# Kernel tuning notes

Measured on AMD Instinct MI355X. Metric: run time of the kernel, lower is better.

## Reference

```python
import jax, jax.numpy as jnp
from jax import lax

D_MODEL = 1024
BATCH = 8
SEQ = 2048
DEPTH = 2
DEC_BATCH = 128
DEC_SEQ = 1
PAST_LEN = 16384

D_POOL = D_MODEL // 2
POOL_WINDOWS = (2, 4, 8, 16)
POOL_GROUPS = len(POOL_WINDOWS)
POOL_GW = D_POOL // POOL_GROUPS
POOL_STATE = max(POOL_WINDOWS) - 1
D_RNN = D_MODEL
RNN_HEADS = 8
RNN_HD = D_RNN // RNN_HEADS
CONV_WIDTH = 4
LRU_C = 8.0
D_CHUNK = D_MODEL // 2
CHUNK = 128
CHUNK_GROUPS = 4
CHUNK_GW = D_CHUNK // CHUNK_GROUPS
N_BRANCH = 3
D_FF = 3 * D_MODEL
FFN_CONV = 3
EPS = 1e-6
IN_COLS = D_POOL + 2 * D_RNN + 2 * D_CHUNK + N_BRANCH * D_MODEL
IN_SPLITS = (D_POOL, D_POOL + D_RNN, D_POOL + 2 * D_RNN, D_POOL + 2 * D_RNN + 2 * D_CHUNK)


def rmsnorm(x, g):
    xf = x.astype(jnp.float32)
    y = xf * lax.rsqrt(jnp.mean(xf * xf, axis=-1, keepdims=True) + EPS)
    return (y * g.astype(jnp.float32)).astype(x.dtype)


def causal_dwconv(x_ext, w, b):
    c = x_ext.shape[-1]
    y = lax.conv_general_dilated(x_ext, w[:, None, :].astype(x_ext.dtype), window_strides=(1,),
                                 padding='VALID', dimension_numbers=('NWC', 'WIO', 'NWC'),
                                 feature_group_count=c)
    return y + b


def multiscale_pool(a_ext, pos, pool_w, pool_scale):
    bn, length, _ = a_ext.shape
    t = length - POOL_STATE
    af = a_ext.astype(jnp.float32)
    cs = jnp.concatenate([jnp.zeros((bn, 1, D_POOL), jnp.float32), jnp.cumsum(af, axis=1)], axis=1)
    hi = cs[:, POOL_STATE + 1:]
    lo = jnp.concatenate([cs[:, POOL_STATE + 1 - w: POOL_STATE + 1 - w + t, g * POOL_GW:(g + 1) * POOL_GW]
                          for g, w in enumerate(POOL_WINDOWS)], axis=-1)
    win = jnp.repeat(jnp.array(POOL_WINDOWS, jnp.int32), POOL_GW)
    cnt = jnp.minimum(pos[:, None] + 1, win[None, :]).astype(jnp.float32)
    d = (hi - lo) / cnt - af[:, POOL_STATE:]
    d = d.reshape(bn, t, POOL_GROUPS, POOL_GW)
    y = jnp.einsum('btgi,gij->btgj', d, pool_w.astype(jnp.float32)).reshape(bn, t, D_POOL)
    return (y * pool_scale.astype(jnp.float32)).astype(a_ext.dtype)


def block_diag(x, w, b):
    xh = x.reshape(*x.shape[:-1], RNN_HEADS, RNN_HD)
    return jnp.einsum('bthi,hij->bthj', xh, w).reshape(x.shape) + b


def _lin_combine(left, right):
    a_l, b_l = left
    a_r, b_r = right
    return a_l * a_r, a_r * b_l + b_r


def rg_lru(xc, h0, wa, ba, wx, bx, lam):
    r = jax.nn.sigmoid(block_diag(xc, wa, ba).astype(jnp.float32))
    i = jax.nn.sigmoid(block_diag(xc, wx, bx).astype(jnp.float32))
    log_a = -LRU_C * r * jax.nn.softplus(-lam.astype(jnp.float32))
    a = jnp.exp(log_a)
    b = jnp.sqrt(-jnp.expm1(2.0 * log_a)) * (i * xc.astype(jnp.float32))
    b = b.at[:, 0].add(a[:, 0] * h0.astype(jnp.float32))
    _, h = lax.associative_scan(_lin_combine, (a, b), axis=1)
    return h.astype(xc.dtype), h[:, -1].astype(xc.dtype)


def chunk_mlp(uv, vnorm_g, ws, bs):
    u, v = jnp.split(uv, 2, axis=-1)
    v = rmsnorm(v, vnorm_g)
    bn, t, _ = v.shape
    n_chunks = -(-t // CHUNK)
    tp = n_chunks * CHUNK
    vp = jnp.pad(v, ((0, 0), (0, tp - t), (0, 0))).reshape(bn, n_chunks, CHUNK, CHUNK_GROUPS, CHUNK_GW)
    mask = jnp.tril(jnp.ones((CHUNK, CHUNK), dtype=bool))
    ws_c = jnp.where(mask[None], ws, 0)
    mix = jnp.einsum('gij,bcjgd->bcigd', ws_c, vp) + jnp.swapaxes(bs, 0, 1)[:, :, None]
    mix = mix.reshape(bn, tp, D_CHUNK)[:, :t]
    return u * mix, v


def conv_ffn(xn, prefix, wg, wu, cw, cb, wd):
    g_pre = xn @ wg
    ext = jnp.concatenate([prefix.astype(g_pre.dtype), g_pre], axis=1)
    h = jax.nn.gelu(causal_dwconv(ext, cw, cb)) * (xn @ wu)
    return h @ wd, ext[:, -(FFN_CONV - 1):]


def decoder_layer(x, pos, pool_prefix, rconv_prefix, h0, ffn_prefix, lp):
    xn = rmsnorm(x, lp['norm1_g'])
    z = xn @ lp['w_in']
    a_in, b_x, b_gate, c_uv, gates = jnp.split(z, IN_SPLITS, axis=-1)
    a_ext = jnp.concatenate([pool_prefix.astype(a_in.dtype), a_in], axis=1)
    ya = multiscale_pool(a_ext, pos, lp['pool_w'], lp['pool_scale'])
    b_ext = jnp.concatenate([rconv_prefix.astype(b_x.dtype), b_x], axis=1)
    bc = causal_dwconv(b_ext, lp['rnn_conv_w'], lp['rnn_conv_b'])
    h, h_last = rg_lru(bc, h0, lp['lru_wa'], lp['lru_ba'], lp['lru_wx'], lp['lru_bx'], lp['lru_lambda'])
    yb = jax.nn.gelu(b_gate) * h
    yc, v_rows = chunk_mlp(jax.nn.gelu(c_uv), lp['chunk_vnorm_g'], lp['chunk_ws'], lp['chunk_bs'])
    ga, gb, gc = jnp.split(jax.nn.sigmoid(gates), N_BRANCH, axis=-1)
    merged = ga * (ya @ lp['w_pa']) + gb * (yb @ lp['w_pb']) + gc * (yc @ lp['w_pc'])
    x = x + merged @ lp['w_o']
    f, ffn_state = conv_ffn(rmsnorm(x, lp['norm2_g']), ffn_prefix, lp['ffn_wg'], lp['ffn_wu'],
                            lp['ffn_conv_w'], lp['ffn_conv_b'], lp['ffn_wd'])
    x = x + f
    return x, a_ext[:, -POOL_STATE:], b_ext[:, -(CONV_WIDTH - 1):], h_last, ffn_state, v_rows


def setup_inputs(seed: int = 0) -> dict:
    key = jax.random.key(seed)
    ks = jax.random.split(key, 40)
    f32 = jnp.float32

    def nrm(k, shape, scale):
        return jax.random.normal(k, shape, f32) * scale

    u = jax.random.uniform(ks[16], (DEPTH, D_RNN), f32, minval=0.9, maxval=0.999)
    s = u ** (1.0 / LRU_C)
    lam = jnp.log(s) - jnp.log1p(-s)
    return {
        'x_prompt': nrm(ks[0], (BATCH, SEQ, D_MODEL), 1.0),
        'x_sample': nrm(ks[1], (DEC_BATCH, DEC_SEQ, D_MODEL), 1.0),
        'state_pool': nrm(ks[2], (DEPTH, DEC_BATCH, POOL_STATE, D_POOL), 1.0),
        'state_rnn_conv': nrm(ks[3], (DEPTH, DEC_BATCH, CONV_WIDTH - 1, D_RNN), 1.0),
        'state_rnn_h': nrm(ks[4], (DEPTH, DEC_BATCH, D_RNN), 0.5),
        'state_ffn_conv': nrm(ks[5], (DEPTH, DEC_BATCH, FFN_CONV - 1, D_FF), 1.0),
        'norm1_g': 1.0 + nrm(ks[6], (DEPTH, D_MODEL), 0.05),
        'w_in': nrm(ks[7], (DEPTH, D_MODEL, IN_COLS), D_MODEL ** -0.5),
        'pool_w': nrm(ks[8], (DEPTH, POOL_GROUPS, POOL_GW, POOL_GW), POOL_GW ** -0.5),
        'pool_scale': 1.0 + nrm(ks[9], (DEPTH, D_POOL), 0.05),
        'rnn_conv_w': nrm(ks[10], (DEPTH, CONV_WIDTH, D_RNN), CONV_WIDTH ** -0.5),
        'rnn_conv_b': nrm(ks[11], (DEPTH, D_RNN), 0.01),
        'lru_wa': nrm(ks[12], (DEPTH, RNN_HEADS, RNN_HD, RNN_HD), RNN_HD ** -0.5),
        'lru_ba': nrm(ks[13], (DEPTH, D_RNN), 0.01),
        'lru_wx': nrm(ks[14], (DEPTH, RNN_HEADS, RNN_HD, RNN_HD), RNN_HD ** -0.5),
        'lru_bx': nrm(ks[15], (DEPTH, D_RNN), 0.01),
        'lru_lambda': lam,
        'chunk_vnorm_g': 1.0 + nrm(ks[17], (DEPTH, D_CHUNK), 0.05),
        'chunk_ws': nrm(ks[18], (DEPTH, CHUNK_GROUPS, CHUNK, CHUNK), CHUNK ** -0.5),
        'chunk_bs': 1.0 + nrm(ks[19], (DEPTH, CHUNK_GROUPS, CHUNK), 0.01),
        'w_pa': nrm(ks[20], (DEPTH, D_POOL, D_MODEL), D_POOL ** -0.5),
        'w_pb': nrm(ks[21], (DEPTH, D_RNN, D_MODEL), D_RNN ** -0.5),
        'w_pc': nrm(ks[22], (DEPTH, D_CHUNK, D_MODEL), D_CHUNK ** -0.5),
        'w_o': nrm(ks[23], (DEPTH, D_MODEL, D_MODEL), D_MODEL ** -0.5),
        'norm2_g': 1.0 + nrm(ks[24], (DEPTH, D_MODEL), 0.05),
        'ffn_wg': nrm(ks[25], (DEPTH, D_MODEL, D_FF), D_MODEL ** -0.5),
        'ffn_wu': nrm(ks[26], (DEPTH, D_MODEL, D_FF), D_MODEL ** -0.5),
        'ffn_conv_w': nrm(ks[27], (DEPTH, FFN_CONV, D_FF), FFN_CONV ** -0.5),
        'ffn_conv_b': nrm(ks[28], (DEPTH, D_FF), 0.01),
        'ffn_wd': nrm(ks[29], (DEPTH, D_FF, D_MODEL), D_FF ** -0.5),
        'final_norm_g': 1.0 + nrm(ks[30], (D_MODEL,), 0.05),
    }


def reference(x_prompt, x_sample, state_pool, state_rnn_conv, state_rnn_h, state_ffn_conv,
              norm1_g, w_in, pool_w, pool_scale, rnn_conv_w, rnn_conv_b, lru_wa, lru_ba, lru_wx, lru_bx,
              lru_lambda, chunk_vnorm_g, chunk_ws, chunk_bs, w_pa, w_pb, w_pc, w_o, norm2_g,
              ffn_wg, ffn_wu, ffn_conv_w, ffn_conv_b, ffn_wd, final_norm_g):
    bp, tp = x_prompt.shape[0], x_prompt.shape[1]
    ts = x_sample.shape[1]
    pos_p = jnp.arange(tp, dtype=jnp.int32)
    pos_s = PAST_LEN + jnp.arange(ts, dtype=jnp.int32)
    dt = x_prompt.dtype
    xp, xs = x_prompt, x_sample
    pool_p, pool_s, rc_p, rc_s, h_p, h_s, ff_p, ff_s, cv_s = [], [], [], [], [], [], [], [], []
    for l in range(DEPTH):
        lp = {'norm1_g': norm1_g[l], 'w_in': w_in[l], 'pool_w': pool_w[l], 'pool_scale': pool_scale[l],
              'rnn_conv_w': rnn_conv_w[l], 'rnn_conv_b': rnn_conv_b[l], 'lru_wa': lru_wa[l],
              'lru_ba': lru_ba[l], 'lru_wx': lru_wx[l], 'lru_bx': lru_bx[l], 'lru_lambda': lru_lambda[l],
              'chunk_vnorm_g': chunk_vnorm_g[l], 'chunk_ws': chunk_ws[l], 'chunk_bs': chunk_bs[l],
              'w_pa': w_pa[l], 'w_pb': w_pb[l], 'w_pc': w_pc[l], 'w_o': w_o[l], 'norm2_g': norm2_g[l],
              'ffn_wg': ffn_wg[l], 'ffn_wu': ffn_wu[l], 'ffn_conv_w': ffn_conv_w[l],
              'ffn_conv_b': ffn_conv_b[l], 'ffn_wd': ffn_wd[l]}
        xp, a1, b1, c1, d1, _ = decoder_layer(
            xp, pos_p, jnp.zeros((bp, POOL_STATE, D_POOL), dt), jnp.zeros((bp, CONV_WIDTH - 1, D_RNN), dt),
            jnp.zeros((bp, D_RNN), dt), jnp.zeros((bp, FFN_CONV - 1, D_FF), dt), lp)
        xs, a2, b2, c2, d2, v2 = decoder_layer(
            xs, pos_s, state_pool[l], state_rnn_conv[l], state_rnn_h[l], state_ffn_conv[l], lp)
        pool_p.append(a1); pool_s.append(a2)
        rc_p.append(b1); rc_s.append(b2)
        h_p.append(c1); h_s.append(c2)
        ff_p.append(d1); ff_s.append(d2)
        cv_s.append(v2)
    y_prompt = rmsnorm(xp, final_norm_g)
    y_sample = rmsnorm(xs, final_norm_g)
    return (y_prompt, y_sample,
            jnp.stack(pool_p), jnp.stack(pool_s),
            jnp.stack(rc_p), jnp.stack(rc_s),
            jnp.stack(h_p), jnp.stack(h_s),
            jnp.stack(ff_p), jnp.stack(ff_s),
            jnp.stack(cv_s))
```

## Files before the change

### kernel.hip

```cpp
#include <hip/hip_runtime.h>
#include <hip/hip_cooperative_groups.h>
#include <cstdio>
#include <cstdint>
namespace cg = cooperative_groups;

#define LAS __attribute__((address_space(3)))
typedef unsigned short bf16_t;
typedef short bf16x8 __attribute__((ext_vector_type(8)));
typedef float f32x4 __attribute__((ext_vector_type(4)));
typedef float f32x2 __attribute__((ext_vector_type(2)));
typedef unsigned u32x4 __attribute__((ext_vector_type(4)));
typedef unsigned u32x2 __attribute__((ext_vector_type(2)));

constexpr int DM = 1024, NB = 8, SEQ = 2048, MPR = NB * SEQ, NS = 128, MROWS = MPR + NS, MPAD = 16640, NTM = MPAD / 256;
constexpr int DPOOL = 512, DRNN = 1024, DCH = 512, DFF = 3072, INCOLS = 6656, ZC = 3584;
constexpr int NLAYER = 2, PH_PER_LAYER = 13, NPH = NLAYER * PH_PER_LAYER + 1;
constexpr size_t O_Y = 0;
constexpr size_t O_POOL_P = (size_t)MROWS * DM;
constexpr size_t O_POOL_S = O_POOL_P + (size_t)2 * NB * 15 * DPOOL;
constexpr size_t O_RC_P = O_POOL_S + (size_t)2 * NS * 15 * DPOOL;
constexpr size_t O_RC_S = O_RC_P + (size_t)2 * NB * 3 * DRNN;
constexpr size_t O_H_P = O_RC_S + (size_t)2 * NS * 3 * DRNN;
constexpr size_t O_H_S = O_H_P + (size_t)2 * NB * DRNN;
constexpr size_t O_FF_P = O_H_S + (size_t)2 * NS * DRNN;
// ... 123 lines not shown
#pragma unroll 1
        for (int t = 0; t < nt; t += 2) {
            const bool last = (t == nt - 2);
            const char* a1 = cA + (size_t)(t + 1) * kstep;
            const char* a2 = last ? nA : cA + (size_t)(t + 2) * kstep; const char* b2 = last ? nB : cB + (size_t)(t + 2) * kstep;
            const char* a3 = a2 + kstep; const char* b3 = b2 + kstep;
            PG8_LDB(B0, 0, 0); PG8_LDB(B1, 0, 1); PG8_SCHED; PG8_LDA(At, 0, 0); PG8_STAGE(PG8_SA(1, 1), a1 + hstepA, voffA);
            PG8_WAIT_V(8); PG8_WAIT_L(0); PG8_BAR; PG8_MMA(0, 0, At, B0); PG8_MMA(0, 1, At, B1); PG8_BAR; PG8_SCHED;
            PG8_LDA(At, 0, 1); PG8_STAGE(PG8_SB(0, 0), b2, voffB); PG8_STAGE(PG8_SB(0, 1), b2 + hstepB, voffB); PG8_STAGE(PG8_SA(0, 0), a2, voffA);
            PG8_WAIT_V(8); PG8_WAIT_L(0); PG8_BAR; PG8_MMA(1, 0, At, B0); PG8_MMA(1, 1, At, B1); PG8_BAR; PG8_SCHED;
            PG8_LDB(B0, 1, 0); PG8_LDB(B1, 1, 1); PG8_SCHED; PG8_LDA(At, 1, 0); PG8_STAGE(PG8_SA(0, 1), a2 + hstepA, voffA);
            PG8_WAIT_V(8); PG8_WAIT_L(0); PG8_BAR; PG8_MMA(0, 0, At, B0); PG8_MMA(0, 1, At, B1); PG8_BAR; PG8_SCHED;
            PG8_LDA(At, 1, 1); PG8_STAGE(PG8_SB(1, 0), b3, voffB); PG8_STAGE(PG8_SB(1, 1), b3 + hstepB, voffB); PG8_STAGE(PG8_SA(1, 0), a3, voffA);
            PG8_WAIT_V(8); PG8_WAIT_L(0); PG8_BAR; PG8_MMA(1, 0, At, B0); PG8_MMA(1, 1, At, B1); PG8_BAR; PG8_SCHED;
        }
        if (wr == 0) PG8_BAR;
        { int fr2 = fr, fq2 = fq; asm volatile("" : "+v"(fr2), "+v"(fq2));
          E(acc, cur, wr, wc, fr2, fq2); }
        if (!has_next) break;
#pragma unroll
        for (int a = 0; a < 2; ++a)
#pragma unroll
            for (int b = 0; b < 2; ++b)
#pragma unroll
                for (int m = 0; m < 4; ++m)
#pragma unroll
                    for (int n = 0; n < 2; ++n) acc[a][b][m][n] = (f32x4){0.f, 0.f, 0.f, 0.f};
        cur = nxt; cA = nA; cB = nB; ++ui;
        if (wr == 1) PG8_BAR;
    }
    PG8_WAIT_V(0);
    PG8_BAR;
#undef PG8_SA
#undef PG8_SB
#undef PG8_STAGE
#undef PG8_LDA
#undef PG8_LDB
#undef PG8_MMA
#undef PG8_WAIT_V
#undef PG8_WAIT_L
#undef PG8_BAR
#undef PG8_SCHED
}
}
using pg8::Unit;

#define EPI_ARGS const f32x4 (&acc)[2][2][4][2], const Unit& u, int wr, int wc, int fr, int fq
struct EpiZ {
    static constexpr bool PERM = true;
    bf16_t* Z; float* out; int l;
    __device__ __forceinline__ void operator()(EPI_ARGS) const {
        const int pn = u.pn; bf16_t* base; int ld, ct; bool act;
        if (pn < 2) { base = Z; ld = 512; ct = pn * 256; act = false; }
        else if (pn < 6) { base = Z + UE; ld = 1024; ct = (pn - 2) * 256; act = false; }
        else if (pn < 10) { base = Z + 3 * UE; ld = 1024; ct = (pn - 6) * 256; act = true; }
        else if (pn < 12) { base = Z + 5 * UE; ld = 512; ct = (pn - 10) * 256; act = true; }
        else { base = Z + 6 * UE; ld = 512; ct = (pn - 12) * 256; act = true; }
        const bool st = (pn < 6) && (((u.pm & 7) == 7) || u.pm == 64);
#pragma unroll
        for (int ai = 0; ai < 2; ++ai)
#pragma unroll
            for (int m = 0; m < 4; ++m) {
                const int row = u.pm * 256 + ai * 128 + wr * 64 + m * 16 + fr;
#pragma unroll
                for (int bj = 0; bj < 2; ++bj) {
                    f32x4 v0 = acc[ai][bj][m][0], v1 = acc[ai][bj][m][1];
                    const int c = ct + bj * 128 + wc * 32 + 8 * fq;
                    if (st) {
                        float* o = nullptr;
                        if (row < MPR) { const int t = row & 2047, b = row >> 11;
                            if (pn < 2) { if (t >= 2033) o = out + O_POOL_P + ((size_t)(l * NB + b) * 15 + (t - 2033)) * DPOOL + c; }
                            else { if (t >= 2045) o = out + O_RC_P + ((size_t)(l * NB + b) * 3 + (t - 2045)) * DRNN + c; } }
                        else if (row < MROWS) { const int s = row - MPR;
                            if (pn < 2) o = out + O_POOL_S + ((size_t)(l * NS + s) * 15 + 14) * DPOOL + c;
                            else o = out + O_RC_S + ((size_t)(l * NS + s) * 3 + 2) * DRNN + c; }
                        if (o) { *(f32x4*)o = v0; *(f32x4*)(o + 4) = v1; }
                    }
                    if (act) { v0 = gelu4(v0); v1 = gelu4(v1); }
                    *(u32x4*)(base + (size_t)row * ld + c) = pack8(v0, v1);
                    asm volatile("" ::: "memory");
                }
            }
    }
};
struct EpiRI {
    static constexpr bool PERM = true;
    const bf16_t* BC; bf16_t* LA; bf16_t* BV; const float* ba; const float* bx; const float* sp;
    __device__ __forceinline__ void operator()(EPI_ARGS) const {
        const int ch = u.pn * 128 + wc * 32 + 8 * fq;
#pragma unroll
        for (int n = 0; n < 2; ++n) {
            const f32x4 ba0 = *(const f32x4*)(ba + ch + 4 * n), bx0 = *(const f32x4*)(bx + ch + 4 * n), sp0 = *(const f32x4*)(sp + ch + 4 * n);
#pragma unroll
            for (int ai = 0; ai < 2; ++ai)
#pragma unroll
                for (int m = 0; m < 4; ++m) {
                    const int row = u.pm * 256 + ai * 128 + wr * 64 + m * 16 + fr;
                    const u32x2 xw = *(const u32x2*)(BC + (size_t)row * DRNN + ch + 4 * n);
                    const f32x4 xc = (f32x4){bf_lo(xw.x), bf_hi(xw.x), bf_lo(xw.y), bf_hi(xw.y)};
                    const f32x4 r0 = sigm4(acc[ai][0][m][n] + ba0), i0 = sigm4(acc[ai][1][m][n] + bx0);
                    const f32x4 la0 = r0 * sp0; f32x4 b0;
#pragma unroll
                    for (int j = 0; j < 4; ++j) { const float x = -2.f * la0[j];
                        const float em = x < 0.03f ? x * (1.f - x * (0.5f - x * (0.16666667f - x * 0.041666668f))) : 1.f - __expf(-x);
                        b0[j] = __builtin_sqrtf(em) * i0[j] * xc[j]; }
                    u32x2 wl, wb; wl.x = pk2(la0[0], la0[1]); wl.y = pk2(la0[2], la0[3]); wb.x = pk2(b0[0], b0[1]); wb.y = pk2(b0[2], b0[3]);
                    *(u32x2*)(LA + (size_t)row * DRNN + ch + 4 * n) = wl;
                    *(u32x2*)(BV + (size_t)row * DRNN + ch + 4 * n) = wb;
                    asm volatile("" ::: "memory");
                }
        }
    }
};
struct EpiG {
    static constexpr bool PERM = true;
    bf16_t* G;
    __device__ __forceinline__ void operator()(EPI_ARGS) const {
#pragma unroll
        for (int ai = 0; ai < 2; ++ai)
#pragma unroll
            for (int m = 0; m < 4; ++m) {
                const int row = u.pm * 256 + ai * 128 + wr * 64 + m * 16 + fr;
#pragma unroll
                for (int bj = 0; bj < 2; ++bj) {
                    const int c = u.pn * 256 + bj * 128 + wc * 32 + 8 * fq;
                    *(u32x4*)(G + (size_t)row * 3072 + c) = pack8(sigm4(acc[ai][bj][m][0]), sigm4(acc[ai][bj][m][1]));
                    asm volatile("" ::: "memory");
                }
            }
    }
};
struct EpiP {
    static constexpr bool PERM = true;
    bf16_t* G; int goff;
    __device__ __forceinline__ void operator()(EPI_ARGS) const {
#pragma unroll
        for (int ai = 0; ai < 2; ++ai)
#pragma unroll
            for (int m = 0; m < 4; ++m) {
                const int row = u.pm * 256 + ai * 128 + wr * 64 + m * 16 + fr;
#pragma unroll
                for (int bj = 0; bj < 2; ++bj) {
                    const int c = goff + u.pn * 256 + bj * 128 + wc * 32 + 8 * fq;
                    u32x4* p = (u32x4*)(G + (size_t)row * 3072 + c);
                    const F8 gt = unpack8(*p);
                    *p = pack8(gt.a * acc[ai][bj][m][0], gt.b * acc[ai][bj][m][1]);
                    asm volatile("" ::: "memory");
                }
            }
    }
};
struct EpiX {
    static constexpr bool PERM = false;
    const float* xin_p; const float* xin_s; float* xout;
    __device__ __forceinline__ void operator()(EPI_ARGS) const {
#pragma unroll
        for (int ai = 0; ai < 2; ++ai)
#pragma unroll
            for (int m = 0; m < 4; ++m) {
                const int row = u.pm * 256 + ai * 128 + wr * 64 + m * 16 + fr;
                if (row < MROWS) {
                    const float* src = row < MPR ? xin_p + (size_t)row * DM : xin_s + (size_t)(row - MPR) * DM;
                    float* dst = xout + (size_t)row * DM;
#pragma unroll
                    for (int bj = 0; bj < 2; ++bj)
#pragma unroll
                        for (int n = 0; n < 2; ++n) {
                            const int c = u.pn * 256 + bj * 128 + wc * 32 + 16 * n + 4 * fq;
                            *(f32x4*)(dst + c) = *(const f32x4*)(src + c) + acc[ai][bj][m][n];
                        }
                    asm volatile("" ::: "memory");
                }
            }
    }
};
struct EpiGpre {
    static constexpr bool PERM = true;
    bf16_t* GP; float* out; int l;
    __device__ __forceinline__ void operator()(EPI_ARGS) const {
        const bool st = ((u.pm & 7) == 7) || u.pm == 64;
#pragma unroll
        for (int ai = 0; ai < 2; ++ai)
#pragma unroll
            for (int m = 0; m < 4; ++m) {
                const int row = u.pm * 256 + ai * 128 + wr * 64 + m * 16 + fr;
#pragma unroll
                for (int bj = 0; bj < 2; ++bj) {
                    const f32x4 v0 = acc[ai][bj][m][0], v1 = acc[ai][bj][m][1];
                    const int c = u.pn * 256 + bj * 128 + wc * 32 + 8 * fq;
                    if (st) {
                        float* o = nullptr;
                        if (row < MPR) { const int t = row & 2047, b = row >> 11; if (t >= 2046) o = out + O_FF_P + ((size_t)(l * NB + b) * 2 + (t - 2046)) * DFF + c; }
                        else if (row < MROWS) { const int s = row - MPR; o = out + O_FF_S + ((size_t)(l * NS + s) * 2 + 1) * DFF + c; }
                        if (o) { *(f32x4*)o = v0; *(f32x4*)(o + 4) = v1; }
                    }
                    *(u32x4*)(GP + (size_t)row * 3072 + c) = pack8(v0, v1);
                    asm volatile("" ::: "memory");
                }
            }
    }
};
struct EpiH {
    static constexpr bool PERM = true;
    const bf16_t* GP; bf16_t* H; const float* cw; const float* cb; const float* st;
    __device__ __forceinline__ void operator()(EPI_ARGS) const {
#pragma unroll
        for (int bj = 0; bj < 2; ++bj) {
            const int c = u.pn * 256 + bj * 128 + wc * 32 + 8 * fq;
            const f32x4 w00 = *(const f32x4*)(cw + c), w01 = *(const f32x4*)(cw + c + 4);
            const f32x4 w10 = *(const f32x4*)(cw + DFF + c), w11 = *(const f32x4*)(cw + DFF + c + 4);
            const f32x4 w20 = *(const f32x4*)(cw + 2 * DFF + c), w21 = *(const f32x4*)(cw + 2 * DFF + c + 4);
            const f32x4 cb0 = *(const f32x4*)(cb + c), cb1 = *(const f32x4*)(cb + c + 4);
#pragma unroll
            for (int ai = 0; ai < 2; ++ai)
#pragma unroll
                for (int m = 0; m < 4; ++m) {
                    const int row = u.pm * 256 + ai * 128 + wr * 64 + m * 16 + fr;
                    const F8 g0 = unpack8(*(const u32x4*)(GP + (size_t)row * 3072 + c));
                    f32x4 s0 = cb0 + w20 * g0.a, s1 = cb1 + w21 * g0.b;
                    if (row < MPR) { const int t = row & 2047;
                        if (t >= 1) { const F8 g1 = unpack8(*(const u32x4*)(GP + (size_t)(row - 1) * 3072 + c)); s0 += w10 * g1.a; s1 += w11 * g1.b; }
                        if (t >= 2) { const F8 g2 = unpack8(*(const u32x4*)(GP + (size_t)(row - 2) * 3072 + c)); s0 += w00 * g2.a; s1 += w01 * g2.b; } }
                    else if (row < MROWS) { const float* sp = st + (size_t)(row - MPR) * 2 * DFF + c;
                        s0 += w00 * *(const f32x4*)sp + w10 * *(const f32x4*)(sp + DFF); s1 += w01 * *(const f32x4*)(sp + 4) + w11 * *(const f32x4*)(sp + DFF + 4); }
                    *(u32x4*)(H + (size_t)row * 3072 + c) = pack8(gelu4(s0) * acc[ai][bj][m][0], gelu4(s1) * acc[ai][bj][m][1]);
                    asm volatile("" ::: "memory");
                }
        }
    }
};

__device__ __forceinline__ void transpose_item(const float* W, int K, int N, bf16_t* WT, LAS float* scr, int item, int lane) {
    const int nblk = N / 32, kb = item / nblk, nb = item % nblk, k0 = 64 * kb, n0 = 32 * nb;
#pragma unroll 8
    for (int i = 0; i < 32; ++i) { const int kk = 2 * i + (lane >> 5); scr[kk * 33 + (lane & 31)] = W[(size_t)(k0 + kk) * N + n0 + (lane & 31)]; }
    asm volatile("s_waitcnt lgkmcnt(0)" ::: "memory");
    const int c = lane & 7;
#pragma unroll
    for (int j = 0; j < 4; ++j) { const int n = (lane >> 3) + 8 * j; const LAS float* s = scr + (8 * c) * 33 + n;
        u32x4 o; o.x = pk2(s[0 * 33], s[1 * 33]); o.y = pk2(s[2 * 33], s[3 * 33]); o.z = pk2(s[4 * 33], s[5 * 33]); o.w = pk2(s[6 * 33], s[7 * 33]);
        *(u32x4*)(WT + (size_t)(n0 + n) * K + k0 + 8 * c) = o; }
    asm volatile("s_waitcnt lgkmcnt(0)" ::: "memory");
}
__device__ __forceinline__ void rms_row_bf16(const float* xrow, const float* g, bf16_t* orow, int lane) {
    const f32x4* xr = (const f32x4*)xrow + lane; f32x4 v[4]; float s = 0.f;
#pragma unroll
    for (int j = 0; j < 4; ++j) { v[j] = xr[64 * j]; s += (v[j][0] * v[j][0] + v[j][1] * v[j][1]) + (v[j][2] * v[j][2] + v[j][3] * v[j][3]); }
    const float rstd = rsqrtf(wave_sum(s) * (1.f / DM) + 1e-6f);
    const f32x4* gr = (const f32x4*)g + lane; u32x2* o8 = (u32x2*)orow + lane;
#pragma unroll
    for (int j = 0; j < 4; ++j) { const f32x4 o = v[j] * rstd * gr[64 * j]; u32x2 w; w.x = pk2(o[0], o[1]); w.y = pk2(o[2], o[3]); o8[64 * j] = w; }
}
__device__ __forceinline__ void rms_rows(const float* xp, const float* xs, const float* g, bf16_t* XN, int gw, int ngw, int lane) {
    for (int row = gw; row < MPAD; row += ngw) {
        if (row < MROWS) rms_row_bf16(row < MPR ? xp + (size_t)row * DM : xs + (size_t)(row - MPR) * DM, g, XN + (size_t)row * DM, lane);
        else { u32x2* o8 = (u32x2*)(XN + (size_t)row * DM) + lane; u32x2 z; z.x = 0u; z.y = 0u;
#pragma unroll
            for (int j = 0; j < 4; ++j) o8[64 * j] = z; }
    }
}

__device__ __forceinline__ void phase_prep(const Params& p, int l, LAS unsigned char* lds, const float* xp, const float* xs, int bid, int G) {
    int tid = threadIdx.x; asm volatile("" : "+v"(tid));
    const int wave = tid >> 6, lane = tid & 63;
    const int gw = bid * 8 + wave, ngw = G * 8;
    bf16_t* W = (bf16_t*)(p.ws + WS_W);
    LAS float* scr = (LAS float*)(lds + wave * 8448);
    const float* w_in = p.in[7] + (size_t)l * DM * INCOLS; const float* w_pb = p.in[21] + (size_t)l * DRNN * DM; const float* w_pc = p.in[22] + (size_t)l * DCH * DM;
    const float* w_o = p.in[23] + (size_t)l * DM * DM; const float* wg = p.in[25] + (size_t)l * DM * DFF; const float* wu = p.in[26] + (size_t)l * DM * DFF; const float* wd = p.in[29] + (size_t)l * DFF * DM;
    constexpr int I_IN = (DM / 64) * (INCOLS / 32), I_PB = (DRNN / 64) * (DM / 32), I_PC = (DCH / 64) * (DM / 32), I_O = (DM / 64) * (DM / 32), I_G = (DM / 64) * (DFF / 32), I_D = (DFF / 64) * (DM / 32);
    constexpr int NITEMS = I_IN + I_PB + I_PC + I_O + 2 * I_G + I_D;
    for (int it = gw; it < NITEMS; it += ngw) {
        int r = it;
        if (r < I_IN) { transpose_item(w_in, DM, INCOLS, W + W_IN, scr, r, lane); continue; } r -= I_IN;
        if (r < I_PB) { transpose_item(w_pb, DRNN, DM, W + W_PB, scr, r, lane); continue; } r -= I_PB;
        if (r < I_PC) { transpose_item(w_pc, DCH, DM, W + W_PC, scr, r, lane); continue; } r -= I_PC;
        if (r < I_O) { transpose_item(w_o, DM, DM, W + W_O, scr, r, lane); continue; } r -= I_O;
        if (r < I_G) { transpose_item(wg, DM, DFF, W + W_G, scr, r, lane); continue; } r -= I_G;
        if (r < I_G) { transpose_item(wu, DM, DFF, W + W_U, scr, r, lane); continue; } r -= I_G;
        transpose_item(wd, DFF, DM, W + W_D, scr, r, lane);
    }
    const int gt = bid * 512 + tid, ngt = G * 512;
    { const float* pw = p.in[8] + (size_t)l * 4 * 128 * 128; const float* ps = p.in[9] + (size_t)l * DPOOL; const float* w_pa = p.in[20] + (size_t)l * DPOOL * DM;
      for (int idx = gt; idx < DPOOL * DM; idx += ngt) { const int n = idx & 1023, kp = idx >> 10, g = kp >> 7;
          const float* pr = pw + (size_t)kp * 128; const float* sr = ps + g * 128; const float* wr_ = w_pa + (size_t)g * 128 * DM + n; float s = 0.f;
#pragma unroll 8
          for (int j = 0; j < 128; ++j) s += pr[j] * sr[j] * wr_[(size_t)j * DM];
          W[W_PA + (size_t)n * DPOOL + kp] = f2bf(s); } }
    { const float* wa = p.in[12] + (size_t)l * 8 * 128 * 128; const float* wx = p.in[14] + (size_t)l * 8 * 128 * 128;
      for (int idx = gt; idx < 8 * 256 * 256; idx += ngt) { const int k = idx & 255, n = (idx >> 8) & 255, h = idx >> 16; float v = 0.f;
          if ((k >> 7) == (h & 1)) v = (n < 128 ? wa : wx)[((size_t)h * 128 + (k & 127)) * 128 + (n & 127)];
          W[W_RI + idx] = f2bf(v); } }
    if (gt < DRNN) ((float*)(p.ws + WS_SP))[gt] = -8.f * log1pf(__expf(-p.in[16][(size_t)l * DRNN + gt]));
    rms_rows(xp, xs, p.in[6] + (size_t)l * DM, (bf16_t*)(p.ws + WS_XN), gw, ngw, lane);
}

__device__ __forceinline__ void phase_mix(const Params& p, int l, LAS unsigned char* lds, int bid, int G) {
    int tid = threadIdx.x; asm volatile("" : "+v"(tid));
    const int wave = tid >> 6, lane = tid & 63;
    const bf16_t* Za = (const bf16_t*)(p.ws + WS_Z); const bf16_t* Zbx = Za + UE; const bf16_t* Zgu = Za + 5 * UE; const bf16_t* Zgv = Za + 6 * UE;
    bf16_t* Y0 = (bf16_t*)(p.ws + WS_Y); bf16_t* Yd = Y0 + 2 * UE; bf16_t* Yc = Y0 + 3 * UE;
    const float* vg = p.in[17] + (size_t)l * DCH; const float* cws = p.in[18] + (size_t)l * 4 * 128 * 128; const float* cbs = p.in[19] + (size_t)l * 4 * 128;
    if (bid < 128) {
        const int r0 = bid * 128;
        LAS float* rstd = (LAS float*)lds; LAS bf16_t* VT = (LAS bf16_t*)(lds + 1024);
        { const int j = tid >> 2, q = tid & 3; const u32x4* src = (const u32x4*)(Zgv + (size_t)(r0 + j) * DCH + q * 128); float s = 0.f;
#pragma unroll
          for (int i = 0; i < 16; ++i) { const F8 v = unpack8(src[i]); s += (v.a[0] * v.a[0] + v.a[1] * v.a[1]) + (v.a[2] * v.a[2] + v.a[3] * v.a[3]) + (v.b[0] * v.b[0] + v.b[1] * v.b[1]) + (v.b[2] * v.b[2] + v.b[3] * v.b[3]); }
          s += __shfl_xor(s, 1); s += __shfl_xor(s, 2);
          if (q == 0) rstd[j] = rsqrtf(s * (1.f / DCH) + 1e-6f); }
        __syncthreads();
        const int fr = lane & 15, fq = lane >> 4;
        for (int g = 0; g < 4; ++g) {
// ... 147 lines not shown
        for (int j = 0; j < 4; ++j) { v[j] = xr[64 * j]; s += (v[j][0] * v[j][0] + v[j][1] * v[j][1]) + (v[j][2] * v[j][2] + v[j][3] * v[j][3]); }
        const float rstd = rsqrtf(wave_sum(s) * (1.f / DM) + 1e-6f); const f32x4* gr = (const f32x4*)g + lane;
#pragma unroll
        for (int j = 0; j < 4; ++j) xr[64 * j] = v[j] * rstd * gr[64 * j];
    }
}


#define XB_TMO      128
#define XB_XCNT(j)  (256  + 64 * (j))
#define XB_XSUB(j)  (1280 + 64 * (j))
#define XB_XGEN(j)  (2304 + 64 * (j))
#define XB_TOP      3328
#define XB_TOPGEN   3392
#define XCD_BAR_WORDS 3456
#define XB_SPIN_CAP (1u << 18)
__device__ __forceinline__ unsigned xb_ld(unsigned* p)              { return __hip_atomic_load(p, __ATOMIC_RELAXED, __HIP_MEMORY_SCOPE_AGENT); }
__device__ __forceinline__ unsigned xb_add(unsigned* p, unsigned v) { return __hip_atomic_fetch_add(p, v, __ATOMIC_RELAXED, __HIP_MEMORY_SCOPE_AGENT); }
__device__ __forceinline__ unsigned xb_xcc_id() { return (unsigned)__builtin_amdgcn_s_getreg((3 << 11) | 20) & 0xFu; }
#define XB_SPIN(cond, bar) do { unsigned _sp = 0; while (cond) { __builtin_amdgcn_s_sleep(1); \
    if ((++_sp & 255u) == 0u) { if (xb_ld(&(bar)[XB_TMO])) break; if (_sp > XB_SPIN_CAP) { atomicAdd(&(bar)[XB_TMO], 1u); break; } } } } while (0)
__device__ __forceinline__ void xcd_barrier_complete(unsigned* bar, unsigned x, unsigned G, unsigned& nloc, unsigned& nx) {
    unsigned sum, cnt, mine, sp = 0u;
    for (;;) {
        sum = 0u; cnt = 0u; mine = 0u;
#pragma unroll
        for (unsigned j = 0; j < 16; ++j) { const unsigned c = xb_ld(&bar[XB_XCNT(j)]); sum += c; cnt += (c > 0u) ? 1u : 0u; mine = (j == x) ? c : mine; }
        if (sum == G) break;
        __builtin_amdgcn_s_sleep(1);
        if ((++sp & 255u) == 0u) { if (xb_ld(&bar[XB_TMO])) break; if (sp > XB_SPIN_CAP) { atomicAdd(&bar[XB_TMO], 1u); break; } }
    }
    nloc = mine > 0u ? mine : 1u; nx = cnt > 0u ? cnt : 1u;
}
__device__ __forceinline__ void xcd_barrier(unsigned* bar, volatile LAS unsigned* st, unsigned G) {
    asm volatile("s_waitcnt vmcnt(0)" ::: "memory");
    __syncthreads();
    if (threadIdx.x == 0) {
        const unsigned x = xb_xcc_id();
        __builtin_amdgcn_s_waitcnt(0);
        unsigned nloc = st[0], nx = st[1];
        if (nloc == 0u) { xcd_barrier_complete(bar, x, G, nloc, nx); st[0] = nloc; st[1] = nx; }
        const unsigned old = xb_add(&bar[XB_XSUB(x)], 1u);
        const unsigned gen = old / nloc;
        if (old + 1u == (gen + 1u) * nloc) {
            __builtin_amdgcn_fence(__ATOMIC_RELEASE, "agent");
            asm volatile("s_waitcnt vmcnt(0)" ::: "memory");
            const unsigned og = xb_add(&bar[XB_TOP], 1u);
            const unsigned tg = og / nx;
            if (og + 1u == (tg + 1u) * nx) xb_add(&bar[XB_TOPGEN], 1u);
            else XB_SPIN(xb_ld(&bar[XB_TOPGEN]) == tg, bar);
            __builtin_amdgcn_fence(__ATOMIC_ACQUIRE, "agent");
            xb_add(&bar[XB_XGEN(x)], 1u);
            asm volatile("s_waitcnt vmcnt(0)" ::: "memory");
        } else {
            XB_SPIN(xb_ld(&bar[XB_XGEN(x)]) == gen, bar);
            __builtin_amdgcn_fence(__ATOMIC_ACQUIRE, "agent");
            asm volatile("s_waitcnt vmcnt(0)" ::: "memory");
        }
    }
    __syncthreads();
}

__global__ void __launch_bounds__(512, 2) mega(Params pk) {
    extern __shared__ __attribute__((aligned(16))) unsigned char shm[];
    LAS unsigned char* lds = (LAS unsigned char*)shm;
    cg::grid_group grid = cg::this_grid();
    volatile LAS unsigned* bst = (volatile LAS unsigned*)(lds + 131072 + 1024);
    if (threadIdx.x < 2) bst[threadIdx.x] = 0u;
    if (blockIdx.x == 0) for (int i = threadIdx.x; i < XCD_BAR_WORDS; i += 512) ((unsigned*)(pk.ws + WS_BAR))[i] = 0u;
    __syncthreads();
    bool posted = false;
    for (int ph = pk.ph_lo; ph < pk.ph_hi; ++ph) {
        Params p = pk; int G = gridDim.x, bid = blockIdx.x;
        asm volatile("" : "+s"(p.ws), "+s"(p.out), "+s"(G), "+s"(bid));
        bf16_t* XN = (bf16_t*)(p.ws + WS_XN); bf16_t* Z = (bf16_t*)(p.ws + WS_Z); bf16_t* Y0 = (bf16_t*)(p.ws + WS_Y); bf16_t* W = (bf16_t*)(p.ws + WS_W); bf16_t* H = (bf16_t*)(p.ws + WS_H);
        if (ph == NPH - 1) { phase_final(p, bid, G); }
        else {
            const int l = ph / PH_PER_LAYER, k = ph % PH_PER_LAYER;
            const float* xp = l == 0 ? p.in[0] : p.out; const float* xs = l == 0 ? p.in[1] : p.out + (size_t)MPR * DM;
            pg8::Order S; pg8::Gemm g;
            for (int rep = ((REPMASK >> k) & 1u) ? 2 : 1; rep > 0; --rep)
            switch (k) {
            case 0: phase_prep(p, l, lds, xp, xs, bid, G); break;
            case 1: { S.init(NTM, ZC / 256, G, bid, 0); g = {XN, W + W_IN, DM, DM, DM}; EpiZ E{Z, p.out, l}; pg8::gemm_phase(lds, g, S, E); } break;
            case 2: phase_mix(p, l, lds, bid, G); break;
            case 3: { S.init(NTM, 8, G, bid, 1); g = {Y0, W + W_RI, DRNN, 256, 256};
                      EpiRI E{Y0, Z + UE, Z + 5 * UE, p.in[13] + (size_t)l * DRNN, p.in[15] + (size_t)l * DRNN, (const float*)(p.ws + WS_SP)}; pg8::gemm_phase(lds, g, S, E); } break;
            case 4: phase_scan(p, l, lds, bid, G); break;
            case 5: { S.init(NTM, 12, G, bid, 0); g = {XN, W + W_IN + (size_t)ZC * DM, DM, DM, DM}; EpiG E{Z}; pg8::gemm_phase(lds, g, S, E); } break;
            case 6: { { S.init(NTM, 4, G, bid, 0); g = {Y0 + 2 * UE, W + W_PA, DPOOL, DPOOL, DPOOL}; EpiP E{Z, 0}; pg8::gemm_phase(lds, g, S, E); }
                      { S.init(NTM, 4, G, (bid + 8) % G, 0); g = {Y0, W + W_PB, DRNN, DRNN, DRNN}; EpiP E{Z, 1024}; pg8::gemm_phase(lds, g, S, E); }
                      { S.init(NTM, 4, G, (bid + 16) % G, 0); g = {Y0 + 3 * UE, W + W_PC, DCH, DCH, DCH}; EpiP E{Z, 2048}; pg8::gemm_phase(lds, g, S, E); } } break;
            case 7: phase_merge(p, bid, G); break;
            case 8: { S.init(NTM, 4, G, bid, 0); g = {XN, W + W_O, DM, DM, DM}; EpiX E{xp, xs, p.out}; pg8::gemm_phase(lds, g, S, E); } break;
            case 9: { int tid = threadIdx.x; asm volatile("" : "+v"(tid)); const int wave = tid >> 6, lane = tid & 63; rms_rows(p.out, p.out + (size_t)MPR * DM, p.in[24] + (size_t)l * DM, XN, bid * 8 + wave, G * 8, lane); } break;
            case 10: { S.init(NTM, 12, G, bid, 0); g = {XN, W + W_G, DM, DM, DM}; EpiGpre E{Z, p.out, l}; pg8::gemm_phase(lds, g, S, E); } break;
            case 11: { S.init(NTM, 12, G, bid, 0); g = {XN, W + W_U, DM, DM, DM};
                       EpiH E{Z, H, p.in[27] + (size_t)l * 3 * DFF, p.in[28] + (size_t)l * DFF, p.in[5] + (size_t)l * NS * 2 * DFF}; pg8::gemm_phase(lds, g, S, E); } break;
            default: { S.init(NTM, 4, G, bid, 0); g = {H, W + W_D, DFF, DFF, DFF}; EpiX E{p.out, p.out + (size_t)MPR * DM, p.out}; pg8::gemm_phase(lds, g, S, E); } break;
            }
        }
        if (ph + 1 < pk.ph_hi) {
            if (!posted) {
                grid.sync(); posted = true;
                if (threadIdx.x == 0) (void)xb_add(&((unsigned*)(pk.ws + WS_BAR))[XB_XCNT(xb_xcc_id())], 1u);
            } else xcd_barrier((unsigned*)(pk.ws + WS_BAR), bst, (unsigned)gridDim.x);
            for (int e = 0; e < EXTRA_SYNCS; ++e) xcd_barrier((unsigned*)(pk.ws + WS_BAR), bst, (unsigned)gridDim.x);
        }
    }
}

extern "C" void kernel_launch(void* const* d_in, const int* in_sizes, int n_in, void* d_out, int out_size, void* d_ws, size_t ws_size, hipStream_t stream) {
    static int grid = 0;
    if (grid == 0) {
        int dev = 0, cus = 0, per_cu = 0;
        hipGetDevice(&dev);
        hipDeviceGetAttribute(&cus, hipDeviceAttributeMultiprocessorCount, dev);
        if (hipFuncSetAttribute((const void*)mega, hipFuncAttributeMaxDynamicSharedMemorySize, LDS_BYTES) != hipSuccess) fprintf(stderr, "kernel_launch: hipFuncSetAttribute failed\n");
        if (hipOccupancyMaxActiveBlocksPerMultiprocessor(&per_cu, (const void*)mega, 512, LDS_BYTES) != hipSuccess || per_cu < 1) { fprintf(stderr, "kernel_launch: occupancy query says %d blocks per CU\n", per_cu); per_cu = 1; }
        (void)hipGetLastError();
        grid = cus;
        if (n_in != 31 || ws_size < WS_END) fprintf(stderr, "kernel_launch: unexpected n_in %d / ws_size %zu (need %zu)\n", n_in, ws_size, (size_t)WS_END);
    }
    Params p{};
    for (int i = 0; i < 31; ++i) p.in[i] = (const float*)d_in[i];
    p.out = (float*)d_out; p.ws = (unsigned char*)d_ws; p.ph_lo = 0; p.ph_hi = NPH;
    void* args[] = {&p};
    hipError_t e = hipLaunchCooperativeKernel((const void*)mega, dim3(grid), dim3(512), args, LDS_BYTES, stream);
    if (e != hipSuccess) fprintf(stderr, "cooperative launch failed: %s (grid %d)\n", hipGetErrorString(e), grid);
}
```

Baseline: 2.539 ms.

## Split sample-row GEMM tail into dedicated split-K skinny GEMM path

The persistent kernel's GEMM phases used to tile all 16640 padded rows with 256-row tiles, so the 128 decode rows occupied a whole extra tile row. The prompt GEMMs now cover only the 64 prompt row-tiles. The 128 sample rows are handled by a new skinny split-K routine that works on 16-column strips, reduces partial sums across 8 waves through LDS, and applies per-element sample epilogues. The aim is to remove the padded tail tile, at the cost of duplicated epilogue logic and extra LDS reductions and syncs.

After: 2.322 ms. 1.09x faster.

```diff
diff --git a/kernel.hip b/kernel.hip
--- a/kernel.hip
+++ b/kernel.hip
@@ -229,6 +229,15 @@
                 }
             }
     }
+    __device__ __forceinline__ void sample(int row, int col, f32x4 v) const {
+        const int s = row - MPR; bf16_t* dst;
+        if (col < 512) { dst = Z + (size_t)row * 512 + col; *(f32x4*)(out + O_POOL_S + ((size_t)(l * NS + s) * 15 + 14) * DPOOL + col) = v; }
+        else if (col < 1536) { dst = Z + UE + (size_t)row * 1024 + (col - 512); *(f32x4*)(out + O_RC_S + ((size_t)(l * NS + s) * 3 + 2) * DRNN + (col - 512)) = v; }
+        else if (col < 2560) { dst = Z + 3 * UE + (size_t)row * 1024 + (col - 1536); v = gelu4(v); }
+        else if (col < 3072) { dst = Z + 5 * UE + (size_t)row * 512 + (col - 2560); v = gelu4(v); }
+        else { dst = Z + 6 * UE + (size_t)row * 512 + (col - 3072); v = gelu4(v); }
+        u32x2 w; w.x = pk2(v[0], v[1]); w.y = pk2(v[2], v[3]); *(u32x2*)dst = w;
+    }
 };
 struct EpiRI {
     static constexpr bool PERM = true;
@@ -258,6 +267,18 @@
                 }
         }
     }
+    __device__ __forceinline__ void sample2(int row, int ch, f32x4 vr, f32x4 vi) const {
+        const f32x4 ba0 = *(const f32x4*)(ba + ch), bx0 = *(const f32x4*)(bx + ch), sp0 = *(const f32x4*)(sp + ch);
+        const u32x2 xw = *(const u32x2*)(BC + (size_t)row * DRNN + ch);
+        const f32x4 xc = (f32x4){bf_lo(xw.x), bf_hi(xw.x), bf_lo(xw.y), bf_hi(xw.y)};
+        const f32x4 r0 = sigm4(vr + ba0), i0 = sigm4(vi + bx0), la0 = r0 * sp0; f32x4 b0;
+#pragma unroll
+        for (int j = 0; j < 4; ++j) { const float x = -2.f * la0[j];
+            const float em = x < 0.03f ? x * (1.f - x * (0.5f - x * (0.16666667f - x * 0.041666668f))) : 1.f - __expf(-x);
+            b0[j] = __builtin_sqrtf(em) * i0[j] * xc[j]; }
+        u32x2 wl, wb; wl.x = pk2(la0[0], la0[1]); wl.y = pk2(la0[2], la0[3]); wb.x = pk2(b0[0], b0[1]); wb.y = pk2(b0[2], b0[3]);
+        *(u32x2*)(LA + (size_t)row * DRNN + ch) = wl; *(u32x2*)(BV + (size_t)row * DRNN + ch) = wb;
+    }
 };
 struct EpiG {
     static constexpr bool PERM = true;
@@ -275,6 +296,9 @@
                     asm volatile("" ::: "memory");
                 }
             }
+    }
+    __device__ __forceinline__ void sample(int row, int col, f32x4 v) const {
+        v = sigm4(v); u32x2 w; w.x = pk2(v[0], v[1]); w.y = pk2(v[2], v[3]); *(u32x2*)(G + (size_t)row * 3072 + col) = w;
     }
 };
 struct EpiP {
@@ -296,6 +320,10 @@
                 }
             }
     }
+    __device__ __forceinline__ void sample(int row, int col, f32x4 v) const {
+        u32x2* p = (u32x2*)(G + (size_t)row * 3072 + goff + col); const u32x2 g = *p;
+        u32x2 w; w.x = pk2(bf_lo(g.x) * v[0], bf_hi(g.x) * v[1]); w.y = pk2(bf_lo(g.y) * v[2], bf_hi(g.y) * v[3]); *p = w;
+    }
 };
 struct EpiX {
     static constexpr bool PERM = false;
@@ -319,6 +347,9 @@
                     asm volatile("" ::: "memory");
                 }
             }
+    }
+    __device__ __forceinline__ void sample(int row, int col, f32x4 v) const {
+        *(f32x4*)(xout + (size_t)row * DM + col) = *(const f32x4*)(xin_s + (size_t)(row - MPR) * DM + col) + v;
     }
 };
 struct EpiGpre {
@@ -346,6 +377,10 @@
                 }
             }
     }
+    __device__ __forceinline__ void sample(int row, int col, f32x4 v) const {
+        *(f32x4*)(out + O_FF_S + ((size_t)(l * NS + (row - MPR)) * 2 + 1) * DFF + col) = v;
+        u32x2 w; w.x = pk2(v[0], v[1]); w.y = pk2(v[2], v[3]); *(u32x2*)(GP + (size_t)row * 3072 + col) = w;
+    }
 };
 struct EpiH {
     static constexpr bool PERM = true;
@@ -375,7 +410,58 @@
                 }
         }
     }
+    __device__ __forceinline__ void sample(int row, int col, f32x4 v) const {
+        const u32x2 gw = *(const u32x2*)(GP + (size_t)row * 3072 + col); const f32x4 g0 = (f32x4){bf_lo(gw.x), bf_hi(gw.x), bf_lo(gw.y), bf_hi(gw.y)};
+        const float* sp = st + (size_t)(row - MPR) * 2 * DFF + col;
+        const f32x4 s0 = *(const f32x4*)(cb + col) + *(const f32x4*)(cw + 2 * DFF + col) * g0 + *(const f32x4*)(cw + col) * *(const f32x4*)sp + *(const f32x4*)(cw + DFF + col) * *(const f32x4*)(sp + DFF);
+        const f32x4 h = gelu4(s0) * v; u32x2 w; w.x = pk2(h[0], h[1]); w.y = pk2(h[2], h[3]); *(u32x2*)(H + (size_t)row * 3072 + col) = w;
+    }
 };
+
+template <bool DUAL, class Epi>
+__device__ __forceinline__ void sample_gemm(LAS unsigned char* lds, const bf16_t* A, int lda, const bf16_t* Bt, int ldb, int K, int nstrips, int bid, int G, const Epi& E) {
+    int tid = threadIdx.x; asm volatile("" : "+v"(tid));
+    const int kw = __builtin_amdgcn_readfirstlane(tid >> 6), lane = tid & 63, fr = lane & 15, fq = lane >> 4;
+    const int kslice = K >> 3, nks = kslice >> 5;
+    LAS f32x4* part = (LAS f32x4*)lds;
+    for (int strip = G - 1 - bid; strip < nstrips; strip += G) {
+        int n0 = strip * 16, acol = 0, h = 0, cc = 0;
+        if (DUAL) { h = strip >> 3; cc = (strip & 7) * 16; n0 = h * 256 + cc; acol = (h & ~1) * 128; }
+        f32x4 acc[8], acc2[8];
+#pragma unroll
+        for (int m = 0; m < 8; ++m) { acc[m] = (f32x4){0.f, 0.f, 0.f, 0.f}; acc2[m] = acc[m]; }
+        const bf16_t* bp = Bt + (size_t)(n0 + fr) * ldb + kw * kslice + 8 * fq;
+        const bf16_t* ap = A + (size_t)fr * lda + acol + kw * kslice + 8 * fq;
+#pragma unroll 2
+        for (int ks = 0; ks < nks; ++ks) {
+            const bf16x8 b = *(const bf16x8*)(bp + ks * 32);
+            bf16x8 b2; if (DUAL) b2 = *(const bf16x8*)(bp + (size_t)128 * ldb + ks * 32);
+#pragma unroll
+            for (int m = 0; m < 8; ++m) { const bf16x8 a = *(const bf16x8*)(ap + (size_t)(16 * m) * lda + ks * 32);
+                acc[m] = __builtin_amdgcn_mfma_f32_16x16x32_bf16(b, a, acc[m], 0, 0, 0);
+                if (DUAL) acc2[m] = __builtin_amdgcn_mfma_f32_16x16x32_bf16(b2, a, acc2[m], 0, 0, 0); }
+        }
+#pragma unroll
+        for (int m = 0; m < 8; ++m) part[(kw * 8 + m) * 64 + lane] = acc[m];
+        __syncthreads();
+        f32x4 v = part[kw * 64 + lane];
+#pragma unroll
+        for (int k2 = 1; k2 < 8; ++k2) v += part[(k2 * 8 + kw) * 64 + lane];
+        const int row = MPR + 16 * kw + fr;
+        if constexpr (DUAL) {
+            __syncthreads();
+#pragma unroll
+            for (int m = 0; m < 8; ++m) part[(kw * 8 + m) * 64 + lane] = acc2[m];
+            __syncthreads();
+            f32x4 v2 = part[kw * 64 + lane];
+#pragma unroll
+            for (int k2 = 1; k2 < 8; ++k2) v2 += part[(k2 * 8 + kw) * 64 + lane];
+            E.sample2(row, h * 128 + cc + 4 * fq, v, v2);
+        } else E.sample(row, n0 + 4 * fq, v);
+        __syncthreads();
+    }
+}
+
 
 __device__ __forceinline__ void transpose_item(const float* W, int K, int N, bf16_t* WT, LAS float* scr, int item, int lane) {
     const int nblk = N / 32, kb = item / nblk, nb = item % nblk, k0 = 64 * kb, n0 = 32 * nb;
@@ -689,22 +775,32 @@
             for (int rep = ((REPMASK >> k) & 1u) ? 2 : 1; rep > 0; --rep)
             switch (k) {
             case 0: phase_prep(p, l, lds, xp, xs, bid, G); break;
-            case 1: { S.init(NTM, ZC / 256, G, bid, 0); g = {XN, W + W_IN, DM, DM, DM}; EpiZ E{Z, p.out, l}; pg8::gemm_phase(lds, g, S, E); } break;
+            case 1: { S.init(64, ZC / 256, G, bid, 0); g = {XN, W + W_IN, DM, DM, DM}; EpiZ E{Z, p.out, l}; pg8::gemm_phase(lds, g, S, E);
+                      sample_gemm<false>(lds, XN + (size_t)MPR * DM, DM, W + W_IN, DM, DM, ZC / 16, bid, G, E); } break;
             case 2: phase_mix(p, l, lds, bid, G); break;
-            case 3: { S.init(NTM, 8, G, bid, 1); g = {Y0, W + W_RI, DRNN, 256, 256};
-                      EpiRI E{Y0, Z + UE, Z + 5 * UE, p.in[13] + (size_t)l * DRNN, p.in[15] + (size_t)l * DRNN, (const float*)(p.ws + WS_SP)}; pg8::gemm_phase(lds, g, S, E); } break;
+            case 3: { S.init(64, 8, G, bid, 1); g = {Y0, W + W_RI, DRNN, 256, 256};
+                      EpiRI E{Y0, Z + UE, Z + 5 * UE, p.in[13] + (size_t)l * DRNN, p.in[15] + (size_t)l * DRNN, (const float*)(p.ws + WS_SP)}; pg8::gemm_phase(lds, g, S, E);
+                      sample_gemm<true>(lds, Y0 + (size_t)MPR * DRNN, DRNN, W + W_RI, 256, 256, 64, bid, G, E); } break;
             case 4: phase_scan(p, l, lds, bid, G); break;
-            case 5: { S.init(NTM, 12, G, bid, 0); g = {XN, W + W_IN + (size_t)ZC * DM, DM, DM, DM}; EpiG E{Z}; pg8::gemm_phase(lds, g, S, E); } break;
-            case 6: { { S.init(NTM, 4, G, bid, 0); g = {Y0 + 2 * UE, W + W_PA, DPOOL, DPOOL, DPOOL}; EpiP E{Z, 0}; pg8::gemm_phase(lds, g, S, E); }
-                      { S.init(NTM, 4, G, (bid + 8) % G, 0); g = {Y0, W + W_PB, DRNN, DRNN, DRNN}; EpiP E{Z, 1024}; pg8::gemm_phase(lds, g, S, E); }
-                      { S.init(NTM, 4, G, (bid + 16) % G, 0); g = {Y0 + 3 * UE, W + W_PC, DCH, DCH, DCH}; EpiP E{Z, 2048}; pg8::gemm_phase(lds, g, S, E); } } break;
+            case 5: { S.init(64, 12, G, bid, 0); g = {XN, W + W_IN + (size_t)ZC * DM, DM, DM, DM}; EpiG E{Z}; pg8::gemm_phase(lds, g, S, E);
+                      sample_gemm<false>(lds, XN + (size_t)MPR * DM, DM, W + W_IN + (size_t)ZC * DM, DM, DM, 3072 / 16, bid, G, E); } break;
+            case 6: { { S.init(64, 4, G, bid, 0); g = {Y0 + 2 * UE, W + W_PA, DPOOL, DPOOL, DPOOL}; EpiP E{Z, 0}; pg8::gemm_phase(lds, g, S, E);
+                        sample_gemm<false>(lds, Y0 + 2 * UE + (size_t)MPR * DPOOL, DPOOL, W + W_PA, DPOOL, DPOOL, 64, bid, G, E); }
+                      { S.init(64, 4, G, bid, 0); g = {Y0, W + W_PB, DRNN, DRNN, DRNN}; EpiP E{Z, 1024}; pg8::gemm_phase(lds, g, S, E);
+                        sample_gemm<false>(lds, Y0 + (size_t)MPR * DRNN, DRNN, W + W_PB, DRNN, DRNN, 64, (bid + 64) % G, G, E); }
+                      { S.init(64, 4, G, bid, 0); g = {Y0 + 3 * UE, W + W_PC, DCH, DCH, DCH}; EpiP E{Z, 2048}; pg8::gemm_phase(lds, g, S, E);
+                        sample_gemm<false>(lds, Y0 + 3 * UE + (size_t)MPR * DCH, DCH, W + W_PC, DCH, DCH, 64, (bid + 128) % G, G, E); } } break;
             case 7: phase_merge(p, bid, G); break;
-            case 8: { S.init(NTM, 4, G, bid, 0); g = {XN, W + W_O, DM, DM, DM}; EpiX E{xp, xs, p.out}; pg8::gemm_phase(lds, g, S, E); } break;
+            case 8: { S.init(64, 4, G, bid, 0); g = {XN, W + W_O, DM, DM, DM}; EpiX E{xp, xs, p.out}; pg8::gemm_phase(lds, g, S, E);
+                      sample_gemm<false>(lds, XN + (size_t)MPR * DM, DM, W + W_O, DM, DM, 64, bid, G, E); } break;
             case 9: { int tid = threadIdx.x; asm volatile("" : "+v"(tid)); const int wave = tid >> 6, lane = tid & 63; rms_rows(p.out, p.out + (size_t)MPR * DM, p.in[24] + (size_t)l * DM, XN, bid * 8 + wave, G * 8, lane); } break;
-            case 10: { S.init(NTM, 12, G, bid, 0); g = {XN, W + W_G, DM, DM, DM}; EpiGpre E{Z, p.out, l}; pg8::gemm_phase(lds, g, S, E); } break;
-            case 11: { S.init(NTM, 12, G, bid, 0); g = {XN, W + W_U, DM, DM, DM};
-                       EpiH E{Z, H, p.in[27] + (size_t)l * 3 * DFF, p.in[28] + (size_t)l * DFF, p.in[5] + (size_t)l * NS * 2 * DFF}; pg8::gemm_phase(lds, g, S, E); } break;
-            default: { S.init(NTM, 4, G, bid, 0); g = {H, W + W_D, DFF, DFF, DFF}; EpiX E{p.out, p.out + (size_t)MPR * DM, p.out}; pg8::gemm_phase(lds, g, S, E); } break;
+            case 10: { S.init(64, 12, G, bid, 0); g = {XN, W + W_G, DM, DM, DM}; EpiGpre E{Z, p.out, l}; pg8::gemm_phase(lds, g, S, E);
+                       sample_gemm<false>(lds, XN + (size_t)MPR * DM, DM, W + W_G, DM, DM, 192, bid, G, E); } break;
+            case 11: { S.init(64, 12, G, bid, 0); g = {XN, W + W_U, DM, DM, DM};
+                       EpiH E{Z, H, p.in[27] + (size_t)l * 3 * DFF, p.in[28] + (size_t)l * DFF, p.in[5] + (size_t)l * NS * 2 * DFF}; pg8::gemm_phase(lds, g, S, E);
+                       sample_gemm<false>(lds, XN + (size_t)MPR * DM, DM, W + W_U, DM, DM, 192, bid, G, E); } break;
+            default: { S.init(64, 4, G, bid, 0); g = {H, W + W_D, DFF, DFF, DFF}; EpiX E{p.out, p.out + (size_t)MPR * DM, p.out}; pg8::gemm_phase(lds, g, S, E);
+                       sample_gemm<false>(lds, H + (size_t)MPR * DFF, DFF, W + W_D, DFF, DFF, 64, bid, G, E); } break;
             }
         }
         if (ph + 1 < pk.ph_hi) {
```
